# Kernel optimization log

Hardware: AMD Instinct MI355X
Metric: run time of the kernel (lower is better)

The kernel has to match this reference:

```python
import jax, jax.numpy as jnp
from jax import lax
import numpy as np

D_MODEL = 1024
BATCH = 2
SEQ = 16384
DEPTH = 4

EPS = 1e-6
NEG_INF = -1e30
FORCE = 1e4
HEAD_DIM = 64
D_MIX = D_MODEL
GDN_HEADS = D_MIX // 4 // HEAD_DIM
GDN_WIDTH = GDN_HEADS * HEAD_DIM
GDN_CONV = 4
GDN_CHUNK = 64
NSA_HEADS = D_MIX // 2 // HEAD_DIM
NSA_WIDTH = NSA_HEADS * HEAD_DIM
NSA_KV_HEADS = 2
NSA_GROUP = NSA_HEADS // NSA_KV_HEADS
NSA_KV_WIDTH = NSA_KV_HEADS * HEAD_DIM
CMP_STRIDE = 16
CMP_LEN = 2 * CMP_STRIDE
SLC_BLOCK = 64
N_SELECT = 16
WINDOW = 512
Q_BLOCK = 128
CONV_WIDTH = D_MIX - GDN_WIDTH - NSA_WIDTH
CONV_K = 3
ROPE_THETA = 500000.0
ROT_DIM = HEAD_DIM // 4
D_FF = ((8 * D_MODEL + 3 * 256 - 1) // (3 * 256)) * 256
IN_SIZES = (GDN_WIDTH, GDN_WIDTH, GDN_WIDTH, GDN_WIDTH, GDN_HEADS, GDN_HEADS,
            NSA_WIDTH, NSA_KV_WIDTH, NSA_KV_WIDTH, NSA_KV_WIDTH, NSA_KV_WIDTH, NSA_KV_WIDTH, NSA_KV_WIDTH,
            3 * NSA_HEADS, CONV_WIDTH, CONV_WIDTH, CONV_WIDTH)
D_IN = sum(IN_SIZES)


def rms_norm(x, gain):
    xf = x.astype(jnp.float32)
    y = xf * lax.rsqrt(jnp.mean(xf * xf, axis=-1, keepdims=True) + EPS)
    return (y * gain.astype(jnp.float32)).astype(x.dtype)


def l2_norm(x):
    return x * lax.rsqrt(jnp.sum(x * x, axis=-1, keepdims=True) + EPS)


def causal_depthwise_conv(x, w):
    k = w.shape[0]
    return lax.conv_general_dilated(x, w[:, None, :].astype(x.dtype), window_strides=(1,),
                                    padding=[(k - 1, 0)], dimension_numbers=("NWC", "WIO", "NWC"),
                                    feature_group_count=x.shape[-1])


def rope_tables(positions):
    inv = jnp.float32(ROPE_THETA) ** (-jnp.arange(0, ROT_DIM, 2, dtype=jnp.float32) / ROT_DIM)
    ang = positions.astype(jnp.float32)[..., None] * inv
    return jnp.cos(ang), jnp.sin(ang)


def apply_partial_rope(x, cos, sin):
    extra = x.ndim - 3
    shp = cos.shape[:2] + (1,) * extra + cos.shape[-1:]
    c, s = cos.reshape(shp), sin.reshape(shp)
    half = ROT_DIM // 2
    x1 = x[..., :half].astype(jnp.float32)
    x2 = x[..., half:ROT_DIM].astype(jnp.float32)
    rot = jnp.concatenate([x1 * c - x2 * s, x2 * c + x1 * s], axis=-1).astype(x.dtype)
    return jnp.concatenate([rot, x[..., ROT_DIM:]], axis=-1)


def masked_softmax(scores, mask):
    s = jnp.where(mask, scores.astype(jnp.float32), NEG_INF)
    return jnp.where(mask, jax.nn.softmax(s, axis=-1), 0.0)


def gated_delta_rule(q, k, v, g, beta):
    b, T, h, dk = q.shape
    dv = v.shape[-1]
    n = T // GDN_CHUNK
    q = l2_norm(q.astype(jnp.float32)) * (dk ** -0.5)
    k = l2_norm(k.astype(jnp.float32))
    v = v.astype(jnp.float32)

    def chunks(t):
        return t.reshape(b, n, GDN_CHUNK, h, t.shape[-1]).transpose(0, 3, 1, 2, 4)

    qc, kc, vc = chunks(q), chunks(k), chunks(v)
    gc = g.astype(jnp.float32).reshape(b, n, GDN_CHUNK, h).transpose(0, 3, 1, 2)
    bc = beta.astype(jnp.float32).reshape(b, n, GDN_CHUNK, h).transpose(0, 3, 1, 2)
    gcum = jnp.cumsum(gc, axis=-1)
    tril = jnp.tril(jnp.ones((GDN_CHUNK, GDN_CHUNK), dtype=bool))
    strict = jnp.tril(jnp.ones((GDN_CHUNK, GDN_CHUNK), dtype=bool), -1)
    diff = gcum[..., :, None] - gcum[..., None, :]
    decay = jnp.where(tril, jnp.exp(jnp.where(tril, diff, 0.0)), 0.0)
    kb = kc * bc[..., None]
    a = jnp.where(strict, jnp.einsum("bhncd,bhnsd->bhncs", kb, kc) * decay, 0.0)
    ia = a + jnp.eye(GDN_CHUNK, dtype=jnp.float32)
    rhs = jnp.concatenate([vc * bc[..., None], kb * jnp.exp(gcum)[..., None]], axis=-1)
    sol = lax.linalg.triangular_solve(ia, rhs, left_side=True, lower=True, unit_diagonal=True)
    u, w = sol[..., :dv], sol[..., dv:]
    qk = jnp.where(tril, jnp.einsum("bhncd,bhnsd->bhncs", qc, kc) * decay, 0.0)
    q_dec = qc * jnp.exp(gcum)[..., None]
    k_dec = kc * jnp.exp(gcum[..., -1:] - gcum)[..., None]
    g_last = jnp.exp(gcum[..., -1])

    def step(state, xs):
        u_i, w_i, qd_i, kd_i, qk_i, gl_i = xs
        v_new = u_i - w_i @ state
        o_i = qd_i @ state + qk_i @ v_new
        state = state * gl_i[..., None, None] + jnp.einsum("bhck,bhcv->bhkv", kd_i, v_new)
        return state, o_i

    xs = tuple(jnp.moveaxis(t, 2, 0) for t in (u, w, q_dec, k_dec, qk, g_last))
    s0 = jnp.zeros((b, h, dk, dv), jnp.float32)
    _, o = lax.scan(step, s0, xs)
    return o.transpose(1, 0, 3, 2, 4).reshape(b, T, h, dv)


def compress_blocks(t, pe, w1, w2):
    b, T, g, d = t.shape
    nb = T // CMP_STRIDE
    blk = t.reshape(b, nb, CMP_STRIDE, g, d)
    win = jnp.concatenate([blk[:, :-1], blk[:, 1:]], axis=2) + pe[:, None, :].astype(t.dtype)
    flat = win.transpose(0, 1, 3, 2, 4).reshape(b, nb - 1, g, CMP_LEN * d)
    return jax.nn.gelu(flat @ w1) @ w2


def nsa_attention(q, k_cmp, v_cmp, k_slc, v_slc, k_win, v_win, gate_logits, cos, sin,
                  q_gain, k_gain, cmp_pe, cmp_w1, cmp_w2):
    b, T = q.shape[:2]
    G, R, dh = NSA_KV_HEADS, NSA_GROUP, HEAD_DIM
    kv = lambda t: t.reshape(b, T, G, dh)
    qn = rms_norm(q.reshape(b, T, G, R, dh), q_gain)
    qr = apply_partial_rope(qn, cos, sin)
    kc = rms_norm(compress_blocks(kv(k_cmp), cmp_pe[0], cmp_w1[0], cmp_w2[0]), k_gain[0])
    vc = compress_blocks(kv(v_cmp), cmp_pe[1], cmp_w1[1], cmp_w2[1])
    ks = apply_partial_rope(rms_norm(kv(k_slc), k_gain[1]), cos, sin)
    kw = apply_partial_rope(rms_norm(kv(k_win), k_gain[2]), cos, sin)
    nslc = T // SLC_BLOCK
    n_sel = min(N_SELECT, nslc)
    ks_blk = ks.reshape(b, nslc, SLC_BLOCK, G, dh).transpose(0, 3, 1, 2, 4)
    vs_blk = kv(v_slc).reshape(b, nslc, SLC_BLOCK, G, dh).transpose(0, 3, 1, 2, 4)
    pad = ((0, 0), (WINDOW, 0), (0, 0), (0, 0))
    kw_pad, vw_pad = jnp.pad(kw, pad), jnp.pad(kv(v_win), pad)
    gates = jax.nn.sigmoid(gate_logits.astype(jnp.float32)).reshape(b, T, G, R, 3)
    nc = kc.shape[1]
    cmp_end = jnp.arange(nc) * CMP_STRIDE + CMP_LEN - 1
    ratio = SLC_BLOCK // CMP_STRIDE
    frac = jnp.minimum(CMP_LEN, SLC_BLOCK - CMP_STRIDE * jnp.arange(ratio)).astype(jnp.float32) / CMP_LEN
    scale = dh ** -0.5
    b_ix = jnp.arange(b)[:, None, None, None]
    g_ix = jnp.arange(G)[None, :, None, None]

    def block(i):
        s = i * Q_BLOCK
        tq = s + jnp.arange(Q_BLOCK)
        q_n = lax.dynamic_slice_in_dim(qn, s, Q_BLOCK, 1)
        q_r = lax.dynamic_slice_in_dim(qr, s, Q_BLOCK, 1)
        gt = lax.dynamic_slice_in_dim(gates, s, Q_BLOCK, 1)
        cmask = cmp_end[None, :] <= tq[:, None]
        p_c = masked_softmax(jnp.einsum("bqgrd,bcgd->bgrqc", q_n, kc) * scale, cmask)
        o_c = jnp.einsum("bgrqc,bcgd->bqgrd", p_c.astype(vc.dtype), vc)
        imp = jnp.pad(p_c.sum(axis=2), ((0, 0), (0, 0), (0, 0), (0, 1))).reshape(b, G, Q_BLOCK, nslc, ratio)
        own, spill = imp @ frac, imp @ (1.0 - frac)
        slc = own + jnp.pad(spill[..., :-1], ((0, 0), (0, 0), (0, 0), (1, 0)))
        cur = (tq // SLC_BLOCK)[:, None]
        j = jnp.arange(nslc)[None, :]
        forced = (j == 0) | (j == cur) | (j == cur - 1)
        score = jnp.where(forced, FORCE, jnp.where(j <= cur, slc, -FORCE))
        _, idx = lax.top_k(score, n_sel)
        k_g = ks_blk[b_ix, g_ix, idx].reshape(b, G, Q_BLOCK, n_sel * SLC_BLOCK, dh)
        v_g = vs_blk[b_ix, g_ix, idx].reshape(b, G, Q_BLOCK, n_sel * SLC_BLOCK, dh)
        kpos = (idx[..., None] * SLC_BLOCK + jnp.arange(SLC_BLOCK)).reshape(b, G, Q_BLOCK, -1)
        smask = (kpos <= tq[:, None])[:, :, None]
        p_s = masked_softmax(jnp.einsum("bqgrd,bgqkd->bgrqk", q_r, k_g) * scale, smask)
        o_s = jnp.einsum("bgrqk,bgqkd->bqgrd", p_s.astype(v_g.dtype), v_g)
        kb = lax.dynamic_slice_in_dim(kw_pad, s, Q_BLOCK + WINDOW, 1)
        vb = lax.dynamic_slice_in_dim(vw_pad, s, Q_BLOCK + WINDOW, 1)
        kpos_w = s - WINDOW + jnp.arange(Q_BLOCK + WINDOW)
        dist = tq[:, None] - kpos_w[None, :]
        wmask = (dist >= 0) & (dist < WINDOW) & (kpos_w >= 0)[None, :]
        p_w = masked_softmax(jnp.einsum("bqgrd,bkgd->bgrqk", q_r, kb) * scale, wmask)
        o_w = jnp.einsum("bgrqk,bkgd->bqgrd", p_w.astype(vb.dtype), vb)
        return (gt[..., 0:1] * o_c + gt[..., 1:2] * o_s + gt[..., 2:3] * o_w).astype(q.dtype)

    out = lax.map(block, jnp.arange(T // Q_BLOCK))
    return out.transpose(1, 0, 2, 3, 4, 5).reshape(b, T, NSA_WIDTH)


def setup_inputs(seed: int = 0) -> dict:
    key = jax.random.key(seed)
    ks = jax.random.split(key, 20)
    f32 = jnp.float32
    nrm = lambda k, shp, sc: jax.random.normal(k, shp, f32) * sc
    gain = lambda k, shp: 1.0 + 0.02 * jax.random.normal(k, shp, f32)
    dt = jnp.exp(jax.random.uniform(ks[5], (DEPTH, GDN_HEADS), f32) * (jnp.log(0.1) - jnp.log(0.001)) + jnp.log(0.001))
    return {
        "x": nrm(ks[0], (BATCH, SEQ, D_MODEL), 1.0),
        "positions": jnp.tile(jnp.arange(SEQ, dtype=jnp.int32)[None, :], (BATCH, 1)),
        "attn_norm": gain(ks[1], (DEPTH, D_MODEL)),
        "w_in": nrm(ks[2], (DEPTH, D_MODEL, D_IN), D_MODEL ** -0.5),
        "gdn_conv_w": nrm(ks[3], (DEPTH, GDN_CONV, 3 * GDN_WIDTH), GDN_CONV ** -0.5),
        "gdn_a_log": jnp.log(jax.random.uniform(ks[4], (DEPTH, GDN_HEADS), f32, 1.0, 16.0)),
        "gdn_dt_bias": dt + jnp.log(-jnp.expm1(-dt)),
        "gdn_norm": gain(ks[6], (DEPTH, HEAD_DIM)),
        "nsa_q_norm": gain(ks[7], (DEPTH, HEAD_DIM)),
        "nsa_k_norm": gain(ks[8], (DEPTH, 3, HEAD_DIM)),
        "nsa_cmp_pe": nrm(ks[9], (DEPTH, 2, CMP_LEN, HEAD_DIM), 0.1),
        "nsa_cmp_w1": nrm(ks[10], (DEPTH, 2, CMP_LEN * HEAD_DIM, HEAD_DIM), (CMP_LEN * HEAD_DIM) ** -0.5),
        "nsa_cmp_w2": nrm(ks[11], (DEPTH, 2, HEAD_DIM, HEAD_DIM), HEAD_DIM ** -0.5),
        "conv_w": nrm(ks[12], (DEPTH, CONV_K, CONV_WIDTH), CONV_K ** -0.5),
        "w_out": nrm(ks[13], (DEPTH, D_MIX, D_MODEL), D_MIX ** -0.5),
        "ffn_norm": gain(ks[14], (DEPTH, D_MODEL)),
        "w_gate_up": nrm(ks[15], (DEPTH, D_MODEL, 2 * D_FF), D_MODEL ** -0.5),
        "w_down": nrm(ks[16], (DEPTH, D_FF, D_MODEL), D_FF ** -0.5),
    }


def reference(x, positions, attn_norm, w_in, gdn_conv_w, gdn_a_log, gdn_dt_bias, gdn_norm,
# ... rest of the reference not shown
```

## Files before the change

### kernel.hip

```cpp
#include <hip/hip_runtime.h>
#include <hip/hip_cooperative_groups.h>
#include <cstdio>
#include <cstring>
namespace cg = cooperative_groups;

#ifndef ZTEST
#define ZTEST 0
#endif
typedef unsigned short u16;
typedef unsigned int u32;
typedef __attribute__((ext_vector_type(8))) short bf16x8;
typedef __attribute__((ext_vector_type(4))) short bf16x4;
typedef __attribute__((ext_vector_type(4))) float f32x4;

constexpr int NB = 2, T = 16384, NTOK = NB * T, DM = 1024, DFF = 2816, DEPTH = 4;
constexpr int PJ = 3072;
constexpr int C_GQ = 0, C_GK = 256, C_GV = 512, C_GZ = 768, C_NQ = 1024, C_KCMP = 1536, C_VCMP = 1664,
              C_KSLC = 1792, C_VSLC = 1920, C_KWIN = 2048, C_VWIN = 2176, C_CB = 2304, C_CC = 2560, C_CX = 2816;
constexpr size_t MiB = 1ull << 20;
constexpr size_t OFF_H = 0, OFF_PROJ = 64 * MiB, OFF_SMALL = 256 * MiB, OFF_W = 260 * MiB, OFF_GDN = 288 * MiB,
                 OFF_OG = 384 * MiB, OFF_OC = 416 * MiB, OFF_VT = 480 * MiB, OFF_KC = 496 * MiB, OFF_SEL = 497 * MiB,
                 OFF_ROPE = 499 * MiB, OFF_GL = 501 * MiB, OFF_CNT = 501 * MiB + 65536;
constexpr size_t W_IN = 0, W_OUT = 6553600, W_GU = 8650752, W_DOWN = 20185088, W_C1 = 25952256, W_C2 = 26476544;
constexpr int CHUNK_B = 49152;
constexpr float SC2 = 0.125f * 1.4426950408889634f;

struct Params {
  const float* x_in; const int* positions; const float* attn_norm; const float* w_in; const float* gdn_conv_w;
  const float* gdn_a_log; const float* gdn_dt_bias; const float* gdn_norm; const float* nsa_q_norm;
  const float* nsa_k_norm; const float* cmp_pe; const float* cmp_w1; const float* cmp_w2; const float* conv_w;
  const float* w_out; const float* ffn_norm; const float* w_gate_up; const float* w_down;
  float* out; char* ws;
};


__device__ __forceinline__ int otid() { int t = threadIdx.x; asm volatile("" : "+v"(t)); return t; }
__device__ __forceinline__ int obid() { int t = blockIdx.x; asm volatile("" : "+s"(t)); return t; }
typedef const __attribute__((address_space(4))) Params* KP;
__device__ __forceinline__ KP kargs() {
  KP k = (KP)__builtin_amdgcn_kernarg_segment_ptr();
  asm volatile("" : "+s"(k));
  return k;
}

typedef __bf16 bf2_t __attribute__((ext_vector_type(2)));
typedef float f2_t __attribute__((ext_vector_type(2)));
__device__ __forceinline__ u32 pack2(float a, float b) {
  f2_t v = {a, b};
  bf2_t r = __builtin_convertvector(v, bf2_t);
  return __builtin_bit_cast(u32, r);
}
__device__ __forceinline__ u16 f2bf(float f) { return (u16)(pack2(f, 0.f) & 0xffffu); }
__device__ __forceinline__ float bf2f(u16 h) { return __uint_as_float(((u32)h) << 16); }
__device__ __forceinline__ float wave_sum(float v) {
#pragma unroll
  for (int o = 32; o; o >>= 1) v += __shfl_xor(v, o);
  return v;
}
__device__ __forceinline__ float sigmoidf_(float x) { return 1.f / (1.f + __expf(-x)); }
__device__ __forceinline__ f32x4 mfma16(bf16x8 a, bf16x8 b, f32x4 c) {
  return __builtin_amdgcn_mfma_f32_16x16x32_bf16(a, b, c, 0, 0, 0);
}
__device__ __forceinline__ bf16x8 pack8(f32x4 a, f32x4 b) {
  union { bf16x8 v; u32 u[4]; } r;
  r.u[0] = pack2(a[0], a[1]); r.u[1] = pack2(a[2], a[3]);
  r.u[2] = pack2(b[0], b[1]); r.u[3] = pack2(b[2], b[3]);
  return r.v;
}

__device__ __forceinline__ void rmsnorm_rows(const float* __restrict__ x, const float* __restrict__ gain, u16* __restrict__ h) {
  int lane = otid() & 63;
  int gw = obid() * 4 + (otid() >> 6), nw = gridDim.x * 4;
  for (int row = gw; row < NTOK; row += nw) {
    const float4* xr = (const float4*)(x + (size_t)row * DM);
    float4 v[4];
    float ss = 0.f;
#pragma unroll
    for (int i = 0; i < 4; ++i) {
      v[i] = xr[lane + 64 * i];
      ss += v[i].x * v[i].x + v[i].y * v[i].y + v[i].z * v[i].z + v[i].w * v[i].w;
    }
    ss = wave_sum(ss);
    float rs = rsqrtf(ss * (1.f / DM) + 1e-6f);
#pragma unroll
    for (int i = 0; i < 4; ++i) {
      float4 g = ((const float4*)gain)[lane + 64 * i];
      uint2 o;
      o.x = pack2(v[i].x * rs * g.x, v[i].y * rs * g.y);
      o.y = pack2(v[i].z * rs * g.z, v[i].w * rs * g.w);
      *(uint2*)(h + (size_t)row * DM + (lane + 64 * i) * 4) = o;
    }
  }
}

struct MapId { __device__ int operator()(int n) const { return n; } };
struct MapIn {
  __device__ int operator()(int n) const {
    if (n < 1024) return n;
    if (n < 2304) return n + 8;
    if (n < 3072) return n + 32;
    if (n < 3080) return n - 3072 + 1024;
    if (n < 3104) return n - 3080 + 2312;
    return -1;
  }
};
struct MapGU {
  __device__ int operator()(int n) const {
    int grp = n >> 6, r = n & 63;
    return r < 32 ? grp * 32 + r : DFF + grp * 32 + (r - 32);
  }
};
template <class Map>
__device__ __forceinline__ void transpose_tile(const float* __restrict__ src, int lds_, Map map, u16* __restrict__ dst, int ldd, int n0,
                               int k0, float* t) {
  int tid = otid();
#pragma unroll 4
  for (int i = 0; i < 16; ++i) {
    int k = i * 4 + (tid >> 6), n = tid & 63;
    int sn = map(n0 + n);
    t[k * 65 + n] = sn >= 0 ? src[(size_t)(k0 + k) * lds_ + sn] : 0.f;
  }
  __syncthreads();
#pragma unroll 4
  for (int i = 0; i < 16; ++i) {
    int n = i * 4 + (tid >> 6), k = tid & 63;
    dst[(size_t)(n0 + n) * ldd + k0 + k] = f2bf(t[k * 65 + n]);
  }
  __syncthreads();
}

__device__ __forceinline__ void convert_weights(KP p, int l, char* smem) {
  float* t = (float*)smem;
  char* W = p->ws + OFF_W;
  const int J0 = 800, J1 = J0 + 256, J2 = J1 + 1408, J3 = J2 + 704, J4 = J3 + 64, J5 = J4 + 2;
  for (int job = obid(); job < J5; job += gridDim.x) {
    if (job < J0) {
      transpose_tile(p->w_in + (size_t)l * DM * 3104, 3104, MapIn(), (u16*)(W + W_IN), 1024, (job >> 4) * 64,
                     (job & 15) * 64, t);
    } else if (job < J1) {
      int j = job - J0;
      transpose_tile(p->w_out + (size_t)l * DM * DM, 1024, MapId(), (u16*)(W + W_OUT), 1024, (j >> 4) * 64,
                     (j & 15) * 64, t);
    } else if (job < J2) {
      int j = job - J1;
      transpose_tile(p->w_gate_up + (size_t)l * DM * 2 * DFF, 2 * DFF, MapGU(), (u16*)(W + W_GU), 1024, (j >> 4) * 64,
                     (j & 15) * 64, t);
    } else if (job < J3) {
      int j = job - J2;
      transpose_tile(p->w_down + (size_t)l * DFF * DM, 1024, MapId(), (u16*)(W + W_DOWN), DFF, (j / 44) * 64,
                     (j % 44) * 64, t);
    } else if (job < J4) {
      int j = job - J3;
      int which = j >> 5, kt = j & 31;
      transpose_tile(p->cmp_w1 + (size_t)(l * 2 + which) * 2048 * 64, 64, MapId(),
                     (u16*)(W + W_C1) + (size_t)which * 64 * 2048, 2048, 0, kt * 64, t);
    } else {
      int which = job - J4;
      transpose_tile(p->cmp_w2 + (size_t)(l * 2 + which) * 64 * 64, 64, MapId(), (u16*)(W + W_C2) + which * 4096, 64, 0,
                     0, t);
    }
  }
}

#define WAIT_VM(n) asm volatile("s_waitcnt vmcnt(" #n ")" ::: "memory")
#define RAW_BAR() do { asm volatile("s_waitcnt lgkmcnt(0)" ::: "memory"); __builtin_amdgcn_s_barrier(); } while (0)
typedef __attribute__((ext_vector_type(16))) float f32x16;
template <class Epi>
__device__ __forceinline__ void gemm_phase(const u16* __restrict__ A, int lda, const u16* __restrict__ Bt, int ldb, int K, int ntm,
                           int ntn, char* smem, Epi epi) {
  const int tid = otid(), lane = tid & 63, wv = tid >> 6;
  const int wm = wv >> 1, wn = wv & 1, l31 = lane & 31, hi = lane >> 5;
  const int ntiles = ntm * ntn, nk = K >> 5;
  const int lrow = tid >> 2, lc = tid & 3;
  const int woff = lrow * 64 + ((lc ^ ((lrow >> 2) & 3)) * 16);
  const int sw = (l31 >> 2) & 3;
  const int arow = (wm * 128 + l31) * 64, brow = 16384 + (wn * 64 + l31) * 64;
#define TILE_DECODE(id_, row0_, col0_, tn_)                                                  \
  do {                                                                                       \
    int xcd_ = (id_) & 7, loc_ = (id_) >> 3;                                                 \
    int per_rb_ = 8 * ntn;                                                                   \
    int rb_ = loc_ / per_rb_, rem_ = loc_ % per_rb_;                                         \
    int cb_ = rem_ >> 6, rem2_ = rem_ & 63;                                                  \
    int width_ = (cb_ + 1) * 8 <= ntn ? 8 : ntn - cb_ * 8;                                   \
    int tm_l_ = rb_ * 8 + rem2_ / width_;                                                    \
    tn_ = cb_ * 8 + rem2_ % width_;                                                          \
    row0_ = (tm_l_ * 8 + xcd_) * 256;                                                        \
    col0_ = tn_ * 128;                                                                       \
  } while (0)
#define G_LOAD(R, kt_)                                                       \
  do {                                                                       \
    R##a0 = *(const uint4*)(gA + (kt_) * 32);                                \
    R##a1 = *(const uint4*)(gA + a64 + (kt_) * 32);                          \
    R##a2 = *(const uint4*)(gA + 2 * a64 + (kt_) * 32);                      \
    R##a3 = *(const uint4*)(gA + 3 * a64 + (kt_) * 32);                      \
    R##b0 = *(const uint4*)(gB + (kt_) * 32);                                \
    R##b1 = *(const uint4*)(gB + b64 + (kt_) * 32);                          \
  } while (0)
#define G_WRITE(R, slot_)                                                    \
  do {                                                                       \
    char* st_ = smem + (slot_) * 24576 + woff;                               \
    *(uint4*)(st_) = R##a0;                                                  \
    *(uint4*)(st_ + 4096) = R##a1;                                           \
    *(uint4*)(st_ + 8192) = R##a2;                                           \
    *(uint4*)(st_ + 12288) = R##a3;                                          \
    *(uint4*)(st_ + 16384) = R##b0;                                          \
    *(uint4*)(st_ + 20480) = R##b1;                                          \
  } while (0)
#define MF(accv, bv, av) accv = __builtin_amdgcn_mfma_f32_32x32x16_bf16(bv, av, accv, 0, 0, 0)
#define SB() __builtin_amdgcn_sched_barrier(0)
#define G_ITER(kt_)                                                                              \
  do {                                                                                           \
    const char* st_ = smem + ((kt_) & 1) * 24576;                                                \
    char* wr_ = smem + (((kt_) + 1) & 1) * 24576 + woff;                                         \
    const int p0_ = ((0 + hi) ^ sw) * 16, p1_ = ((2 + hi) ^ sw) * 16;                            \
    bf16x8 b00 = *(const bf16x8*)(st_ + brow + p0_), b01 = *(const bf16x8*)(st_ + brow + 2048 + p0_); \
    bf16x8 a00 = *(const bf16x8*)(st_ + arow + p0_), a01 = *(const bf16x8*)(st_ + arow + 2048 + p0_); \
    bf16x8 a02 = *(const bf16x8*)(st_ + arow + 4096 + p0_), a03 = *(const bf16x8*)(st_ + arow + 6144 + p0_); \
    SB();                                                                                        \
    MF(acc[0][0], b00, a00); MF(acc[0][1], b01, a00);                                            \
    bf16x8 b10 = *(const bf16x8*)(st_ + brow + p1_), b11 = *(const bf16x8*)(st_ + brow + 2048 + p1_); \
    SB();                                                                                        \
    MF(acc[1][0], b00, a01); MF(acc[1][1], b01, a01);                                            \
    bf16x8 a10 = *(const bf16x8*)(st_ + arow + p1_), a11 = *(const bf16x8*)(st_ + arow + 2048 + p1_); \
    SB();                                                                                        \
    MF(acc[2][0], b00, a02); MF(acc[2][1], b01, a02);                                            \
    bf16x8 a12 = *(const bf16x8*)(st_ + arow + 4096 + p1_), a13 = *(const bf16x8*)(st_ + arow + 6144 + p1_); \
    SB();                                                                                        \
    MF(acc[3][0], b00, a03); MF(acc[3][1], b01, a03);                                            \
    *(uint4*)(wr_) = R0a0; *(uint4*)(wr_ + 4096) = R0a1;                                         \
    SB();                                                                                        \
    MF(acc[0][0], b10, a10); MF(acc[0][1], b11, a10);                                            \
    *(uint4*)(wr_ + 8192) = R0a2; *(uint4*)(wr_ + 12288) = R0a3;                                 \
    SB();                                                                                        \
    MF(acc[1][0], b10, a11); MF(acc[1][1], b11, a11);                                            \
    *(uint4*)(wr_ + 16384) = R0b0; *(uint4*)(wr_ + 20480) = R0b1;                                \
    SB();                                                                                        \
    MF(acc[2][0], b10, a12); MF(acc[2][1], b11, a12);                                            \
    { const int kl_ = (kt_) + 2 < nk ? (kt_) + 2 : nk - 1; G_LOAD(R0, kl_); }                    \
    SB();                                                                                        \
    MF(acc[3][0], b10, a13); MF(acc[3][1], b11, a13);                                            \
    RAW_BAR();                                                                                   \
  } while (0)
  const size_t a64 = (size_t)64 * lda, b64 = (size_t)64 * ldb;
  int id = obid();
  int row0 = 0, col0 = 0, tn = 0;
  const u16 *gA = A, *gB = Bt;
  uint4 R0a0, R0a1, R0a2, R0a3, R0b0, R0b1;
  if (id < ntiles) {
    TILE_DECODE(id, row0, col0, tn);
    gA = A + (size_t)(row0 + lrow) * lda + lc * 8;
    gB = Bt + (size_t)(col0 + lrow) * ldb + lc * 8;
    G_LOAD(R0, 0);
  }
  while (id < ntiles) {
    f32x16 acc[4][2];
#pragma unroll
    for (int m = 0; m < 4; ++m)
#pragma unroll
      for (int n = 0; n < 2; ++n)
#pragma unroll
        for (int r = 0; r < 16; ++r) acc[m][n][r] = 0.f;
    G_WRITE(R0, 0);
    G_LOAD(R0, 1);
    RAW_BAR();
    __builtin_amdgcn_s_setprio(1);
    for (int kt = 0; kt < nk; ++kt) G_ITER(kt);
    __builtin_amdgcn_s_setprio(0);
    const int erow = row0 + wm * 128 + l31, ecol = col0 + wn * 64 + hi * 4, etn = tn;
    id += gridDim.x;
    if (id < ntiles) {
      TILE_DECODE(id, row0, col0, tn);
      gA = A + (size_t)(row0 + lrow) * lda + lc * 8;
      gB = Bt + (size_t)(col0 + lrow) * ldb + lc * 8;
      G_LOAD(R0, 0);
    }
    epi(acc, erow, ecol, etn);
  }
}

struct EpiInProj {
  u16* proj; float* small_;
  __device__ __forceinline__ void operator()(f32x16 (&acc)[4][2], int rbase, int cbase, int tn) const {
    if (tn < 24) {
#pragma unroll
      for (int m = 0; m < 4; ++m)
#pragma unroll
        for (int n = 0; n < 2; ++n)
#pragma unroll
          for (int g = 0; g < 4; ++g) {
            uint2 o;
            o.x = pack2(acc[m][n][g * 4 + 0], acc[m][n][g * 4 + 1]);
            o.y = pack2(acc[m][n][g * 4 + 2], acc[m][n][g * 4 + 3]);
            *(uint2*)(proj + (size_t)(rbase + m * 32) * PJ + cbase + n * 32 + g * 8) = o;
          }
    } else {
#pragma unroll
      for (int m = 0; m < 4; ++m)
#pragma unroll
        for (int g = 0; g < 4; ++g) {
          int c = cbase + g * 8 - 3072;
          if (c < 32)
            *(float4*)(small_ + (size_t)(rbase + m * 32) * 32 + c) =
                make_float4(acc[m][0][g * 4 + 0], acc[m][0][g * 4 + 1], acc[m][0][g * 4 + 2], acc[m][0][g * 4 + 3]);
        }
    }
  }
};
struct EpiResid {
  const float* xin; float* xout;
  __device__ __forceinline__ void operator()(f32x16 (&acc)[4][2], int rbase, int cbase, int tn) const {
#pragma unroll
    for (int m = 0; m < 4; ++m)
#pragma unroll
      for (int n = 0; n < 2; ++n)
#pragma unroll
        for (int g = 0; g < 4; ++g) {
          size_t idx = (size_t)(rbase + m * 32) * DM + cbase + n * 32 + g * 8;
          float4 x = *(const float4*)(xin + idx);
          x.x += acc[m][n][g * 4 + 0]; x.y += acc[m][n][g * 4 + 1]; x.z += acc[m][n][g * 4 + 2]; x.w += acc[m][n][g * 4 + 3];
          *(float4*)(xout + idx) = x;
        }
  }
};
struct EpiSwiGLU {
  u16* act;
  __device__ __forceinline__ void operator()(f32x16 (&acc)[4][2], int rbase, int cbase, int tn) const {
    int grp = cbase >> 6, c4 = cbase & 7;
#pragma unroll
    for (int m = 0; m < 4; ++m)
#pragma unroll
      for (int g = 0; g < 4; ++g) {
        float v[4];
#pragma unroll
        for (int r = 0; r < 4; ++r) {
          float gt = acc[m][0][g * 4 + r], up = acc[m][1][g * 4 + r];
          v[r] = gt / (1.f + __expf(-gt)) * up;
        }
        uint2 o;
        o.x = pack2(v[0], v[1]);
        o.y = pack2(v[2], v[3]);
        *(uint2*)(act + (size_t)(rbase + m * 32) * DFF + grp * 32 + g * 8 + c4) = o;
      }
  }
};

__device__ __forceinline__ void gdn_chunk_prep(KP p, int l, char* smem, int job) {
  const int b = job >> 10, h = (job >> 8) & 3, c = job & 255;
  const int tid = otid(), lane = tid & 63, wv = tid >> 6;
  float* sq = (float*)smem;
  float* sk = sq + 64 * 65;
  float* sv = sk + 64 * 65;
  float* sA = sv + 64 * 65;
  float* sgc = sA + 64 * 64;
  float* sbeta = sgc + 64;
  float* seg = sbeta + 64;
  float* sf2 = seg + 64;
  const u16* proj = (const u16*)(p->ws + OFF_PROJ);
  const float* small_ = (const float*)(p->ws + OFF_SMALL);
  const size_t tok0 = (size_t)b * T + c * 64;
  char* cb = p->ws + OFF_GDN + (size_t)((b * 4 + h) * 256 + c) * CHUNK_B;
  float* UT = (float*)cb;
  u16* NW = (u16*)(cb + 16384);
  u16* QD = (u16*)(cb + 24576);
  u16* KDT = (u16*)(cb + 32768);
  u16* QKM = (u16*)(cb + 40960);
  {
    int d = lane, i0 = wv * 16;
#pragma unroll
    for (int seg_ = 0; seg_ < 3; ++seg_) {
      int ch = seg_ * 256 + h * 64 + d;
      const float* cw = p->gdn_conv_w + (size_t)l * 4 * 768 + ch;
      float w0 = cw[0], w1 = cw[768], w2 = cw[1536], w3 = cw[2304];
      float* dst = seg_ == 0 ? sq : (seg_ == 1 ? sk : sv);
      float x0 = 0, x1 = 0, x2 = 0;
      int tl = c * 64 + i0;
      if (tl - 3 >= 0) x0 = bf2f(proj[(tok0 + i0 - 3) * PJ + ch]);
      if (tl - 2 >= 0) x1 = bf2f(proj[(tok0 + i0 - 2) * PJ + ch]);
      if (tl - 1 >= 0) x2 = bf2f(proj[(tok0 + i0 - 1) * PJ + ch]);
      for (int i = 0; i < 16; ++i) {
        float x3 = bf2f(proj[(tok0 + i0 + i) * PJ + ch]);
        float y = w0 * x0 + w1 * x1 + w2 * x2 + w3 * x3;
        dst[(i0 + i) * 65 + d] = y / (1.f + __expf(-y));
        x0 = x1; x1 = x2; x2 = x3;
      }
    }
  }
  if (tid < 64) {
    float gb = small_[(tok0 + tid) * 32 + h], ga = small_[(tok0 + tid) * 32 + 4 + h];
    float xx = ga + p->gdn_dt_bias[l * 4 + h];
    float sp = fmaxf(xx, 0.f) + log1pf(__expf(-fabsf(xx)));
    float g = -__expf(p->gdn_a_log[l * 4 + h]) * sp;
#pragma unroll
    for (int o = 1; o < 64; o <<= 1) {
      float t = __shfl_up(g, o);
      if (lane >= o) g += t;
    }
    float beta = sigmoidf_(gb);
    float eg = __expf(g);
    sgc[tid] = g; sbeta[tid] = beta; seg[tid] = eg; sf2[tid] = beta * eg;
    if (tid == 63) ((float*)(p->ws + OFF_GL))[(b * 4 + h) * 256 + c] = eg;
  }
  __syncthreads();
  if (tid < 128) {
    float* rowp = (tid < 64 ? sq : sk) + (tid & 63) * 65;
    float ss = 0.f;
#pragma unroll 16
    for (int d = 0; d < 64; ++d) ss += rowp[d] * rowp[d];
    const float sc = rsqrtf(ss + 1e-6f) * (tid < 64 ? 0.125f : 1.f);
#pragma unroll 16
    for (int d = 0; d < 64; ++d) rowp[d] *= sc;
  }
  __syncthreads();
  {
    int ti = tid >> 4, tj = tid & 15;
    float kk[4][4], qk[4][4];
#pragma unroll
    for (int a = 0; a < 4; ++a)
#pragma unroll
      for (int bb = 0; bb < 4; ++bb) { kk[a][bb] = 0.f; qk[a][bb] = 0.f; }
    if (tj <= ti) {
      for (int d = 0; d < 64; ++d) {
        float ki[4], kj[4], qi[4];
#pragma unroll
        for (int a = 0; a < 4; ++a) {
          ki[a] = sk[(ti * 4 + a) * 65 + d];
          qi[a] = sq[(ti * 4 + a) * 65 + d];
          kj[a] = sk[(tj * 4 + a) * 65 + d];
        }
#pragma unroll
        for (int a = 0; a < 4; ++a)
#pragma unroll
          for (int bb = 0; bb < 4; ++bb) { kk[a][bb] += ki[a] * kj[bb]; qk[a][bb] += qi[a] * kj[bb]; }
      }
    }
#pragma unroll
    for (int a = 0; a < 4; ++a) {
      int i = ti * 4 + a;
      float gi = sgc[i], bi = sbeta[i];
      uint2 o;
      float qv[4];
#pragma unroll
      for (int bb = 0; bb < 4; ++bb) {
        int j = tj * 4 + bb;
        float dec = (j <= i) ? __expf(gi - sgc[j]) : 0.f;
        sA[i * 64 + j] = (j < i) ? bi * kk[a][bb] * dec : 0.f;
        qv[bb] = qk[a][bb] * dec;
      }
      o.x = pack2(qv[0], qv[1]); o.y = pack2(qv[2], qv[3]);
      *(uint2*)(QKM + i * 64 + tj * 4) = o;
    }
  }
  {
    float gl = sgc[63];
    for (int idx = tid; idx < 4096; idx += 256) {
      int i = idx >> 6, d = idx & 63;
      QD[idx] = f2bf(sq[i * 65 + d] * seg[i]);
      KDT[idx] = f2bf(sk[d * 65 + i] * __expf(gl - sgc[d]));
    }
  }
  __syncthreads();
  if (tid < 128) {
    int cidx = tid;
    const float* src = cidx < 64 ? sv + cidx : sk + (cidx - 64);
    const float* fac = cidx < 64 ? sbeta : sf2;
    float x[64];
#pragma unroll
    for (int i = 0; i < 64; ++i) {
      float s0 = src[i * 65] * fac[i], s1 = 0.f, s2 = 0.f, s3 = 0.f;
#pragma unroll
      for (int j = 0; j < i; ++j) {
        if ((j & 3) == 0) s0 -= sA[i * 64 + j] * x[j];
        else if ((j & 3) == 1) s1 -= sA[i * 64 + j] * x[j];
        else if ((j & 3) == 2) s2 -= sA[i * 64 + j] * x[j];
        else s3 -= sA[i * 64 + j] * x[j];
      }
      x[i] = (s0 + s1) + (s2 + s3);
    }
    if (cidx < 64) {
#pragma unroll
      for (int i = 0; i < 64; i += 4) *(float4*)(UT + cidx * 64 + i) = make_float4(x[i], x[i + 1], x[i + 2], x[i + 3]);
    } else {
#pragma unroll
      for (int i = 0; i < 64; ++i) NW[i * 64 + (cidx - 64)] = f2bf(-x[i]);
    }
  }
  __syncthreads();
}

__device__ __forceinline__ void gdn_scan(KP p, char* smem, int sid) {
  const int b = sid >> 4, h = (sid >> 2) & 3, v0 = (sid & 3) * 16;
  const int tid = otid(), lane = tid & 63, wv = tid >> 6, l15 = lane & 15, quad = lane >> 4;
  u16* Sb = (u16*)smem;
  u16* Vb = Sb + 16 * 72;
  f32x4 S = {0.f, 0.f, 0.f, 0.f};
  { u32 z0 = 0u; asm volatile("" : "+v"(z0)); *(uint2*)(Sb + l15 * 72 + 16 * wv + quad * 4) = make_uint2(z0, z0); }
  __syncthreads();
  const char* gbase = p->ws + OFF_GDN + (size_t)((b * 4 + h) * 256) * CHUNK_B;
  const float* GL = (const float*)(p->ws + OFF_GL) + (b * 4 + h) * 256;
  float* OG = (float*)(p->ws + OFF_OG);
  const int arow = (16 * wv + l15) * 64 + quad * 8;
  f32x4 u, un;
  bf16x8 wA[2], qdA[2], qkA[2], kdA[2], wAn[2], qdAn[2], qkAn[2], kdAn[2];
  float gl, gln;
  {
    const char* cb = gbase;
    u = *(const f32x4*)((const float*)cb + (v0 + l15) * 64 + 16 * wv + quad * 4);
#pragma unroll
    for (int ks = 0; ks < 2; ++ks) {
      wA[ks] = *(const bf16x8*)((const u16*)(cb + 16384) + arow + ks * 32);
      qdA[ks] = *(const bf16x8*)((const u16*)(cb + 24576) + arow + ks * 32);
      kdA[ks] = *(const bf16x8*)((const u16*)(cb + 32768) + arow + ks * 32);
      qkA[ks] = *(const bf16x8*)((const u16*)(cb + 40960) + arow + ks * 32);
    }
    gl = GL[0];
  }
  for (int c = 0; c < 256; ++c) {
    if (c + 1 < 256) {
      const char* cb = gbase + (size_t)(c + 1) * CHUNK_B;
      un = *(const f32x4*)((const float*)cb + (v0 + l15) * 64 + 16 * wv + quad * 4);
#pragma unroll
      for (int ks = 0; ks < 2; ++ks) {
        wAn[ks] = *(const bf16x8*)((const u16*)(cb + 16384) + arow + ks * 32);
        qdAn[ks] = *(const bf16x8*)((const u16*)(cb + 24576) + arow + ks * 32);
        kdAn[ks] = *(const bf16x8*)((const u16*)(cb + 32768) + arow + ks * 32);
        qkAn[ks] = *(const bf16x8*)((const u16*)(cb + 40960) + arow + ks * 32);
      }
      gln = GL[c + 1];
    }
    bf16x8 sB0 = *(const bf16x8*)(Sb + l15 * 72 + quad * 8);
    bf16x8 sB1 = *(const bf16x8*)(Sb + l15 * 72 + 32 + quad * 8);
    f32x4 vn = u;
    vn = mfma16(wA[0], sB0, vn);
    vn = mfma16(wA[1], sB1, vn);
    f32x4 o = {0.f, 0.f, 0.f, 0.f};
    o = mfma16(qdA[0], sB0, o);
    o = mfma16(qdA[1], sB1, o);
    *(uint2*)(Vb + l15 * 72 + 16 * wv + quad * 4) = make_uint2(pack2(vn[0], vn[1]), pack2(vn[2], vn[3]));
    __syncthreads();
    bf16x8 vB0 = *(const bf16x8*)(Vb + l15 * 72 + quad * 8);
    bf16x8 vB1 = *(const bf16x8*)(Vb + l15 * 72 + 32 + quad * 8);
    o = mfma16(qkA[0], vB0, o);
    o = mfma16(qkA[1], vB1, o);
    S[0] *= gl; S[1] *= gl; S[2] *= gl; S[3] *= gl;
    S = mfma16(kdA[0], vB0, S);
    S = mfma16(kdA[1], vB1, S);
    *(uint2*)(Sb + l15 * 72 + 16 * wv + quad * 4) = make_uint2(pack2(S[0], S[1]), pack2(S[2], S[3]));
    size_t orow = (size_t)b * T + c * 64 + 16 * wv + quad * 4;
#pragma unroll
    for (int r = 0; r < 4; ++r) OG[(orow + r) * 256 + h * 64 + v0 + l15] = o[r];
    __syncthreads();
    u = un; gl = gln;
#pragma unroll
    for (int ks = 0; ks < 2; ++ks) { wA[ks] = wAn[ks]; qdA[ks] = qdAn[ks]; kdA[ks] = kdAn[ks]; qkA[ks] = qkAn[ks]; }
  }
}

__device__ __forceinline__ void gdn_finalize(KP p, int l) {
  const int lane = otid() & 63;
  int gw = obid() * 4 + (otid() >> 6), nw = gridDim.x * 4;
  const float* OG = (const float*)(p->ws + OFF_OG);
  const u16* proj = (const u16*)(p->ws + OFF_PROJ);
  u16* mix = (u16*)(p->ws + OFF_H);
  float gn = p->gdn_norm[l * 64 + lane];
  for (int row = gw; row < NTOK * 4; row += nw) {
    int t = row >> 2, h = row & 3;
    float o = OG[(size_t)t * 256 + h * 64 + lane];
    float ss = wave_sum(o * o);
    float z = bf2f(proj[(size_t)t * PJ + C_GZ + h * 64 + lane]);
    float y = o * rsqrtf(ss * (1.f / 64.f) + 1e-6f) * gn * (z / (1.f + __expf(-z)));
    mix[(size_t)t * DM + h * 64 + lane] = f2bf(ZTEST == 4 ? 0.f : y);
  }
}

__device__ __forceinline__ void rope_table(KP p) {
  float* rp = (float*)(p->ws + OFF_ROPE);
  int gt = obid() * blockDim.x + otid(), nt = gridDim.x * blockDim.x;
  for (int idx = gt; idx < NTOK * 8; idx += nt) {
// ... 723 lines not shown
```

Before: 10.57 ms.

## Load 128-byte rows per thread pair and stage two k-steps per global fetch

Reworks the GEMM global-to-LDS staging. Each group of 8 threads now covers a full 64-element row segment, so one global load brings in two 32-wide k-steps, and the shared-memory buffer grows from double to triple buffering. Global loads and LDS writes are issued only on every other k-iteration, which cuts per-iteration address and instruction overhead and makes each global access wider and more coalesced. In exchange it uses more registers (12 staged uint4 values) and more LDS, which may lower occupancy. It also assumes K is a multiple of 64.

```diff
diff --git a/kernel.hip b/kernel.hip
--- a/kernel.hip
+++ b/kernel.hip
@@ -171,8 +171,9 @@
   const int tid = otid(), lane = tid & 63, wv = tid >> 6;
   const int wm = wv >> 1, wn = wv & 1, l31 = lane & 31, hi = lane >> 5;
   const int ntiles = ntm * ntn, nk = K >> 5;
-  const int lrow = tid >> 2, lc = tid & 3;
-  const int woff = lrow * 64 + ((lc ^ ((lrow >> 2) & 3)) * 16);
+  const int lrow = tid >> 3, lc8 = tid & 7;
+  const int woff = lrow * 64 + (((lc8 & 3) ^ ((lrow >> 2) & 3)) * 16);
+  const bool wodd = (lc8 >> 2) != 0;
   const int sw = (l31 >> 2) & 3;
   const int arow = (wm * 128 + l31) * 64, brow = 16384 + (wn * 64 + l31) * 64;
 #define TILE_DECODE(id_, row0_, col0_, tn_)                                                  \
@@ -187,31 +188,24 @@
     row0_ = (tm_l_ * 8 + xcd_) * 256;                                                        \
     col0_ = tn_ * 128;                                                                       \
   } while (0)
-#define G_LOAD(R, kt_)                                                       \
+#define W_LOAD(w_)                                                           \
   do {                                                                       \
-    R##a0 = *(const uint4*)(gA + (kt_) * 32);                                \
-    R##a1 = *(const uint4*)(gA + a64 + (kt_) * 32);                          \
-    R##a2 = *(const uint4*)(gA + 2 * a64 + (kt_) * 32);                      \
-    R##a3 = *(const uint4*)(gA + 3 * a64 + (kt_) * 32);                      \
-    R##b0 = *(const uint4*)(gB + (kt_) * 32);                                \
-    R##b1 = *(const uint4*)(gB + b64 + (kt_) * 32);                          \
-  } while (0)
-#define G_WRITE(R, slot_)                                                    \
-  do {                                                                       \
-    char* st_ = smem + (slot_) * 24576 + woff;                               \
-    *(uint4*)(st_) = R##a0;                                                  \
-    *(uint4*)(st_ + 4096) = R##a1;                                           \
-    *(uint4*)(st_ + 8192) = R##a2;                                           \
-    *(uint4*)(st_ + 12288) = R##a3;                                          \
-    *(uint4*)(st_ + 16384) = R##b0;                                          \
-    *(uint4*)(st_ + 20480) = R##b1;                                          \
+    const u16* pa_ = gA + (w_) * 64;                                         \
+    const u16* pb_ = gB + (w_) * 64;                                         \
+    Ra0 = *(const uint4*)(pa_);           Ra1 = *(const uint4*)(pa_ + a32);  \
+    Ra2 = *(const uint4*)(pa_ + 2 * a32); Ra3 = *(const uint4*)(pa_ + 3 * a32); \
+    Ra4 = *(const uint4*)(pa_ + 4 * a32); Ra5 = *(const uint4*)(pa_ + 5 * a32); \
+    Ra6 = *(const uint4*)(pa_ + 6 * a32); Ra7 = *(const uint4*)(pa_ + 7 * a32); \
+    Rb0 = *(const uint4*)(pb_);           Rb1 = *(const uint4*)(pb_ + b32);  \
+    Rb2 = *(const uint4*)(pb_ + 2 * b32); Rb3 = *(const uint4*)(pb_ + 3 * b32); \
   } while (0)
 #define MF(accv, bv, av) accv = __builtin_amdgcn_mfma_f32_32x32x16_bf16(bv, av, accv, 0, 0, 0)
 #define SB() __builtin_amdgcn_sched_barrier(0)
-#define G_ITER(kt_)                                                                              \
+#define G_ITER(sl_, ODD, wnext_)                                                                 \
   do {                                                                                           \
-    const char* st_ = smem + ((kt_) & 1) * 24576;                                                \
-    char* wr_ = smem + (((kt_) + 1) & 1) * 24576 + woff;                                         \
+    const char* st_ = smem + (sl_) * 24576;                                                      \
+    const int s1_ = (sl_) + 1 >= 3 ? (sl_) - 2 : (sl_) + 1, s2_ = (sl_) + 2 >= 3 ? (sl_) - 1 : (sl_) + 2; \
+    char* wr_ = smem + (wodd ? s2_ : s1_) * 24576 + woff;                                        \
     const int p0_ = ((0 + hi) ^ sw) * 16, p1_ = ((2 + hi) ^ sw) * 16;                            \
     bf16x8 b00 = *(const bf16x8*)(st_ + brow + p0_), b01 = *(const bf16x8*)(st_ + brow + 2048 + p0_); \
     bf16x8 a00 = *(const bf16x8*)(st_ + arow + p0_), a01 = *(const bf16x8*)(st_ + arow + 2048 + p0_); \
@@ -227,30 +221,32 @@
     bf16x8 a12 = *(const bf16x8*)(st_ + arow + 4096 + p1_), a13 = *(const bf16x8*)(st_ + arow + 6144 + p1_); \
     SB();                                                                                        \
     MF(acc[3][0], b00, a03); MF(acc[3][1], b01, a03);                                            \
-    *(uint4*)(wr_) = R0a0; *(uint4*)(wr_ + 4096) = R0a1;                                         \
+    if (ODD) { *(uint4*)(wr_) = Ra0; *(uint4*)(wr_ + 2048) = Ra1; *(uint4*)(wr_ + 4096) = Ra2; } \
     SB();                                                                                        \
     MF(acc[0][0], b10, a10); MF(acc[0][1], b11, a10);                                            \
-    *(uint4*)(wr_ + 8192) = R0a2; *(uint4*)(wr_ + 12288) = R0a3;                                 \
+    if (ODD) { *(uint4*)(wr_ + 6144) = Ra3; *(uint4*)(wr_ + 8192) = Ra4; *(uint4*)(wr_ + 10240) = Ra5; } \
     SB();                                                                                        \
     MF(acc[1][0], b10, a11); MF(acc[1][1], b11, a11);                                            \
-    *(uint4*)(wr_ + 16384) = R0b0; *(uint4*)(wr_ + 20480) = R0b1;                                \
+    if (ODD) { *(uint4*)(wr_ + 12288) = Ra6; *(uint4*)(wr_ + 14336) = Ra7; *(uint4*)(wr_ + 16384) = Rb0; } \
     SB();                                                                                        \
     MF(acc[2][0], b10, a12); MF(acc[2][1], b11, a12);                                            \
-    { const int kl_ = (kt_) + 2 < nk ? (kt_) + 2 : nk - 1; G_LOAD(R0, kl_); }                    \
+    if (ODD) { *(uint4*)(wr_ + 18432) = Rb1; *(uint4*)(wr_ + 20480) = Rb2; *(uint4*)(wr_ + 22528) = Rb3; } \
     SB();                                                                                        \
     MF(acc[3][0], b10, a13); MF(acc[3][1], b11, a13);                                            \
+    if (ODD) { const int wl_ = (wnext_) < nw ? (wnext_) : nw - 1; W_LOAD(wl_); }                 \
     RAW_BAR();                                                                                   \
   } while (0)
-  const size_t a64 = (size_t)64 * lda, b64 = (size_t)64 * ldb;
+  const size_t a32 = (size_t)32 * lda, b32 = (size_t)32 * ldb;
+  const int nw = nk >> 1;
   int id = obid();
   int row0 = 0, col0 = 0, tn = 0;
   const u16 *gA = A, *gB = Bt;
-  uint4 R0a0, R0a1, R0a2, R0a3, R0b0, R0b1;
+  uint4 Ra0, Ra1, Ra2, Ra3, Ra4, Ra5, Ra6, Ra7, Rb0, Rb1, Rb2, Rb3;
   if (id < ntiles) {
     TILE_DECODE(id, row0, col0, tn);
-    gA = A + (size_t)(row0 + lrow) * lda + lc * 8;
-    gB = Bt + (size_t)(col0 + lrow) * ldb + lc * 8;
-    G_LOAD(R0, 0);
+    gA = A + (size_t)(row0 + lrow) * lda + lc8 * 8;
+    gB = Bt + (size_t)(col0 + lrow) * ldb + lc8 * 8;
+    W_LOAD(0);
   }
   while (id < ntiles) {
     f32x16 acc[4][2];
@@ -260,19 +256,30 @@
       for (int n = 0; n < 2; ++n)
 #pragma unroll
         for (int r = 0; r < 16; ++r) acc[m][n][r] = 0.f;
-    G_WRITE(R0, 0);
-    G_LOAD(R0, 1);
+    {
+      char* wr_ = smem + (wodd ? 1 : 0) * 24576 + woff;
+      *(uint4*)(wr_) = Ra0; *(uint4*)(wr_ + 2048) = Ra1; *(uint4*)(wr_ + 4096) = Ra2; *(uint4*)(wr_ + 6144) = Ra3;
+      *(uint4*)(wr_ + 8192) = Ra4; *(uint4*)(wr_ + 10240) = Ra5; *(uint4*)(wr_ + 12288) = Ra6; *(uint4*)(wr_ + 14336) = Ra7;
+      *(uint4*)(wr_ + 16384) = Rb0; *(uint4*)(wr_ + 18432) = Rb1; *(uint4*)(wr_ + 20480) = Rb2; *(uint4*)(wr_ + 22528) = Rb3;
+    }
+    W_LOAD(1);
     RAW_BAR();
     __builtin_amdgcn_s_setprio(1);
-    for (int kt = 0; kt < nk; ++kt) G_ITER(kt);
+    int sl = 0;
+    for (int w = 0; w < nw; ++w) {
+      G_ITER(sl, false, 0);
+      sl = sl + 1 >= 3 ? 0 : sl + 1;
+      G_ITER(sl, true, w + 2);
+      sl = sl + 1 >= 3 ? 0 : sl + 1;
+    }
     __builtin_amdgcn_s_setprio(0);
     const int erow = row0 + wm * 128 + l31, ecol = col0 + wn * 64 + hi * 4, etn = tn;
     id += gridDim.x;
     if (id < ntiles) {
       TILE_DECODE(id, row0, col0, tn);
-      gA = A + (size_t)(row0 + lrow) * lda + lc * 8;
-      gB = Bt + (size_t)(col0 + lrow) * ldb + lc * 8;
-      G_LOAD(R0, 0);
+      gA = A + (size_t)(row0 + lrow) * lda + lc8 * 8;
+      gB = Bt + (size_t)(col0 + lrow) * ldb + lc8 * 8;
+      W_LOAD(0);
     }
     epi(acc, erow, ecol, etn);
   }
```

Result: no change. 10.41 ms (-1.5%).
